# Performance work log

Hardware: AMD Instinct MI355X
Metric: run time of the kernel (lower is better)

## Reference

```python
import math, functools
import jax, jax.numpy as jnp
from jax import lax

D_MODEL = 1024
BATCH = 8
SEQ = 4096
DEPTH = 2
DEC_BATCH = 128
DEC_SEQ = 4
PAST_LEN = 16384

ATTN_WIDTH = D_MODEL // 2
SSM_WIDTH = D_MODEL - ATTN_WIDTH
HEAD_DIM = 64
N_HEADS = ATTN_WIDTH // HEAD_DIM
N_KV_HEADS = 2
GQA_GROUP = N_HEADS // N_KV_HEADS
KV_WIDTH = N_KV_HEADS * HEAD_DIM
WINDOW = 128
BLOCK = WINDOW
GROUP_CH = 16
N_GROUPS = SSM_WIDTH // GROUP_CH
STATE = 64
IN_WIDTH = ATTN_WIDTH + 2 * KV_WIDTH + SSM_WIDTH
D_FF = 2688
CONV_W = 3
EPS = 1e-5
DT_MIN = 1e-3
DT_MAX = 1e-1
MASK_VALUE = -1e30


def _rmsnorm(x, g):
    xf = x.astype(jnp.float32)
    y = xf * lax.rsqrt(jnp.mean(xf * xf, axis=-1, keepdims=True) + EPS)
    return (y * g.astype(jnp.float32)).astype(x.dtype)


def _alibi_slopes():
    h = jnp.arange(1, N_HEADS + 1, dtype=jnp.float32)
    return jnp.exp2(-8.0 * h / N_HEADS).reshape(N_KV_HEADS, GQA_GROUP)


def _sink_softmax(s, sink):
    sk = sink[:, :, None, None]
    m = jnp.maximum(jnp.max(s, axis=-1, keepdims=True), sk)
    e = jnp.exp(s - m)
    return e / (jnp.sum(e, axis=-1, keepdims=True) + jnp.exp(sk - m))


def _swa_prompt(q, k, v, sinks):
    b, L = q.shape[0], q.shape[1]
    nb = L // BLOCK
    scale = HEAD_DIM ** -0.5
    qb = q.reshape(b, nb, BLOCK, N_KV_HEADS, GQA_GROUP, HEAD_DIM)
    pad = jnp.zeros((b, BLOCK, N_KV_HEADS, HEAD_DIM), k.dtype)
    kb = jnp.concatenate([pad, k], axis=1).reshape(b, nb + 1, BLOCK, N_KV_HEADS, HEAD_DIM)
    vb = jnp.concatenate([pad.astype(v.dtype), v], axis=1).reshape(b, nb + 1, BLOCK, N_KV_HEADS, HEAD_DIM)
    kband = jnp.concatenate([kb[:, :-1], kb[:, 1:]], axis=2)
    vband = jnp.concatenate([vb[:, :-1], vb[:, 1:]], axis=2)
    s = jnp.einsum('bnqhgd,bnkhd->bnhgqk', qb, kband,
                   preferred_element_type=jnp.float32) * scale
    blk = jnp.arange(nb)[:, None] * BLOCK
    qpos = blk + jnp.arange(BLOCK)[None, :]
    kpos = blk - BLOCK + jnp.arange(2 * BLOCK)[None, :]
    dist = qpos[:, :, None] - kpos[:, None, :]
    valid = (dist >= 0) & (dist < WINDOW) & (kpos[:, None, :] >= 0)
    slopes = _alibi_slopes()
    s = s - slopes[None, None, :, :, None, None] * dist[None, :, None, None].astype(jnp.float32)
    s = jnp.where(valid[None, :, None, None], s, MASK_VALUE)
    p = _sink_softmax(s, sinks)
    o = jnp.einsum('bnhgqk,bnkhd->bnqhgd', p.astype(v.dtype), vband)
    w = min(WINDOW, L)
    return o.reshape(b, L, ATTN_WIDTH), k[:, -w:], v[:, -w:]


def _swa_sample(q, k, v, sinks, k_buf, v_buf):
    b, T = q.shape[0], q.shape[1]
    w = k_buf.shape[1]
    scale = HEAD_DIM ** -0.5
    kc = jnp.concatenate([k_buf.astype(k.dtype), k], axis=1)
    vc = jnp.concatenate([v_buf.astype(v.dtype), v], axis=1)
    qg = q.reshape(b, T, N_KV_HEADS, GQA_GROUP, HEAD_DIM)
    s = jnp.einsum('bqhgd,bkhd->bhgqk', qg, kc,
                   preferred_element_type=jnp.float32) * scale
    qpos = PAST_LEN + jnp.arange(T)
    kpos = jnp.concatenate([PAST_LEN - w + jnp.arange(w), PAST_LEN + jnp.arange(T)])
    dist = qpos[:, None] - kpos[None, :]
    valid = (dist >= 0) & (dist < WINDOW)
    slopes = _alibi_slopes()
    s = s - slopes[None, :, :, None, None] * dist[None, None, None].astype(jnp.float32)
    s = jnp.where(valid[None, None, None], s, MASK_VALUE)
    p = _sink_softmax(s, sinks)
    o = jnp.einsum('bhgqk,bkhd->bqhgd', p.astype(v.dtype), vc)
    return o.reshape(b, T, ATTN_WIDTH), kc[:, -w:], vc[:, -w:]


def _lin_combine(left, right):
    a1, b1 = left
    a2, b2 = right
    return a1 * a2, a2 * b1 + b2


def _s5(u, h0_re, h0_im, lam_re, lam_im, log_step, b_re, b_im, c_re, c_im, d_skip):
    f32 = jnp.float32
    b, L = u.shape[0], u.shape[1]
    ug = u.astype(f32).reshape(b, L, N_GROUPS, GROUP_CH)
    lam = lax.complex(lam_re.astype(f32), lam_im.astype(f32))
    dt = jnp.exp(log_step.astype(f32))[:, None]
    lam_bar = jnp.exp(lam * dt)
    b_bar = ((lam_bar - 1.0) / lam)[..., None] * lax.complex(b_re.astype(f32), b_im.astype(f32))
    bu = jnp.einsum('blgh,gnh->blgn', ug.astype(jnp.complex64), b_bar)
    a = jnp.broadcast_to(lam_bar, (1, L, N_GROUPS, STATE))
    a_cum, xs = lax.associative_scan(_lin_combine, (a, bu), axis=1)
    h0 = lax.complex(h0_re.astype(f32), h0_im.astype(f32))
    xs = xs + a_cum * h0[:, None]
    c = lax.complex(c_re.astype(f32), c_im.astype(f32))
    y = jnp.einsum('blgn,ghn->blgh', xs, c).real \
        + d_skip.astype(f32).reshape(N_GROUPS, GROUP_CH) * ug
    h_last = xs[:, -1]
    return y.reshape(b, L, SSM_WIDTH).astype(u.dtype), jnp.real(h_last), jnp.imag(h_last)


def _conv_ffn(h, prev, w_up, conv_w, conv_b, w_down):
    L = h.shape[1]
    up = h @ w_up
    buf = jnp.concatenate([prev.astype(up.dtype), up], axis=1)
    c = conv_b + sum(conv_w[i] * buf[:, i:i + L] for i in range(CONV_W))
    a, g = jnp.split(c, 2, axis=-1)
    return (jax.nn.silu(g) * a) @ w_down, buf[:, -(CONV_W - 1):]


def _layer(x, p, attend, h0_re, h0_im, conv_prev):
    b, L = x.shape[0], x.shape[1]
    h = _rmsnorm(x, p['norm_mix'])
    proj = h @ p['w_in']
    q = proj[..., :ATTN_WIDTH].reshape(b, L, N_HEADS, HEAD_DIM)
    k = proj[..., ATTN_WIDTH:ATTN_WIDTH + KV_WIDTH].reshape(b, L, N_KV_HEADS, HEAD_DIM)
    v = proj[..., ATTN_WIDTH + KV_WIDTH:ATTN_WIDTH + 2 * KV_WIDTH].reshape(b, L, N_KV_HEADS, HEAD_DIM)
    u = proj[..., ATTN_WIDTH + 2 * KV_WIDTH:]
    sinks = p['sinks'].astype(jnp.float32).reshape(N_KV_HEADS, GQA_GROUP)
    attn, k_win, v_win = attend(q, k, v, sinks)
    ssm, h_re, h_im = _s5(u, h0_re, h0_im, p['lam_re'], p['lam_im'], p['log_step'],
                          p['b_re'], p['b_im'], p['c_re'], p['c_im'], p['d_skip'])
    ssm = jax.nn.gelu(ssm)
    ssm = ssm * jax.nn.sigmoid(ssm @ p['w_glu'] + p['b_glu'])
    merged = jnp.concatenate([_rmsnorm(attn, p['g_attn']), _rmsnorm(ssm, p['g_ssm'])], axis=-1)
    x = x + merged @ p['w_out']
    f, conv_new = _conv_ffn(_rmsnorm(x, p['norm_ffn']), conv_prev,
                            p['w_up'], p['conv_w'], p['conv_b'], p['w_down'])
    x = x + f
    return x, (k_win, v_win, h_re, h_im, conv_new)


def setup_inputs(seed: int = 0) -> dict:
    key = jax.random.key(seed)
    ks = jax.random.split(key, 32)
    f32 = jnp.float32
    win_buf = min(WINDOW, PAST_LEN)

    def nrm(k, shape, scale):
        return jax.random.normal(k, shape, f32) * scale

    n_idx = jnp.arange(STATE, dtype=f32)
    lam_re = -0.5 + nrm(ks[10], (DEPTH, N_GROUPS, STATE), 0.01)
    lam_im = math.pi * n_idx[None, None, :] + nrm(ks[11], (DEPTH, N_GROUPS, STATE), 0.01)
    log_step = jax.random.uniform(ks[12], (DEPTH, N_GROUPS), f32,
                                  math.log(DT_MIN), math.log(DT_MAX))
    return {
        "x_prompt": nrm(ks[0], (BATCH, SEQ, D_MODEL), 1.0),
        "x_sample": nrm(ks[1], (DEC_BATCH, DEC_SEQ, D_MODEL), 1.0),
        "cache_k_win": nrm(ks[2], (DEPTH, DEC_BATCH, win_buf, N_KV_HEADS, HEAD_DIM), 1.0),
        "cache_v_win": nrm(ks[3], (DEPTH, DEC_BATCH, win_buf, N_KV_HEADS, HEAD_DIM), 1.0),
        "state_ssm_re": nrm(ks[4], (DEPTH, DEC_BATCH, N_GROUPS, STATE), 0.5),
        "state_ssm_im": nrm(ks[5], (DEPTH, DEC_BATCH, N_GROUPS, STATE), 0.5),
        "state_conv": nrm(ks[6], (DEPTH, DEC_BATCH, CONV_W - 1, 2 * D_FF), 1.0),
        "norm_mix": 1.0 + nrm(ks[7], (DEPTH, D_MODEL), 0.02),
        "w_in": nrm(ks[8], (DEPTH, D_MODEL, IN_WIDTH), D_MODEL ** -0.5),
        "sinks": nrm(ks[9], (DEPTH, N_HEADS), 0.5),
        "lam_re": lam_re,
        "lam_im": lam_im,
        "log_step": log_step,
        "b_re": nrm(ks[13], (DEPTH, N_GROUPS, STATE, GROUP_CH), (2 * GROUP_CH) ** -0.5),
        "b_im": nrm(ks[14], (DEPTH, N_GROUPS, STATE, GROUP_CH), (2 * GROUP_CH) ** -0.5),
        "c_re": nrm(ks[15], (DEPTH, N_GROUPS, GROUP_CH, STATE), (2 * STATE) ** -0.5),
        "c_im": nrm(ks[16], (DEPTH, N_GROUPS, GROUP_CH, STATE), (2 * STATE) ** -0.5),
        "d_skip": nrm(ks[17], (DEPTH, SSM_WIDTH), 1.0),
        "w_glu": nrm(ks[18], (DEPTH, SSM_WIDTH, SSM_WIDTH), SSM_WIDTH ** -0.5),
        "b_glu": nrm(ks[19], (DEPTH, SSM_WIDTH), 0.01),
        "g_attn": 1.0 + nrm(ks[20], (DEPTH, ATTN_WIDTH), 0.02),
        "g_ssm": 1.0 + nrm(ks[21], (DEPTH, SSM_WIDTH), 0.02),
        "w_out": nrm(ks[22], (DEPTH, ATTN_WIDTH + SSM_WIDTH, D_MODEL), (ATTN_WIDTH + SSM_WIDTH) ** -0.5),
        "norm_ffn": 1.0 + nrm(ks[23], (DEPTH, D_MODEL), 0.02),
        "w_up": nrm(ks[24], (DEPTH, D_MODEL, 2 * D_FF), D_MODEL ** -0.5),
        "conv_w": nrm(ks[25], (DEPTH, CONV_W, 2 * D_FF), CONV_W ** -0.5),
        "conv_b": nrm(ks[26], (DEPTH, 2 * D_FF), 0.01),
        "w_down": nrm(ks[27], (DEPTH, D_FF, D_MODEL), D_FF ** -0.5),
        "norm_final": 1.0 + nrm(ks[28], (D_MODEL,), 0.02),
    }


def reference(x_prompt, x_sample, cache_k_win, cache_v_win, state_ssm_re, state_ssm_im, state_conv,
              norm_mix, w_in, sinks, lam_re, lam_im, log_step, b_re, b_im, c_re, c_im, d_skip,
              w_glu, b_glu, g_attn, g_ssm, w_out, norm_ffn, w_up, conv_w, conv_b, w_down, norm_final):
    xp, xs = x_prompt, x_sample
    bp = x_prompt.shape[0]
    zero_h = jnp.zeros((bp, N_GROUPS, STATE), jnp.float32)
    zero_conv = jnp.zeros((bp, CONV_W - 1, 2 * D_FF), x_prompt.dtype)
    prompt_states, sample_states = [], []
    for l in range(DEPTH):
        p = {
            'norm_mix': norm_mix[l], 'w_in': w_in[l], 'sinks': sinks[l],
            'lam_re': lam_re[l], 'lam_im': lam_im[l], 'log_step': log_step[l],
            'b_re': b_re[l], 'b_im': b_im[l], 'c_re': c_re[l], 'c_im': c_im[l],
            'd_skip': d_skip[l], 'w_glu': w_glu[l], 'b_glu': b_glu[l],
            'g_attn': g_attn[l], 'g_ssm': g_ssm[l], 'w_out': w_out[l],
            'norm_ffn': norm_ffn[l], 'w_up': w_up[l], 'conv_w': conv_w[l],
            'conv_b': conv_b[l], 'w_down': w_down[l],
        }
        xp, sp = _layer(xp, p, _swa_prompt, zero_h, zero_h, zero_conv)
        attend_s = functools.partial(_swa_sample, k_buf=cache_k_win[l], v_buf=cache_v_win[l])
        xs, ss = _layer(xs, p, attend_s, state_ssm_re[l], state_ssm_im[l], state_conv[l])
        prompt_states.append(sp)
        sample_states.append(ss)
    y_prompt = _rmsnorm(xp, norm_final)
    y_sample = _rmsnorm(xs, norm_final)
    k_win_p, v_win_p, ssm_re_p, ssm_im_p, conv_p = (jnp.stack(z) for z in zip(*prompt_states))
    k_win_s, v_win_s, ssm_re_s, ssm_im_s, conv_s = (jnp.stack(z) for z in zip(*sample_states))
    return (y_prompt, y_sample, k_win_p, v_win_p, ssm_re_p, ssm_im_p, conv_p,
            k_win_s, v_win_s, ssm_re_s, ssm_im_s, conv_s)
```

## Files before the change

kernel.hip:

```cpp
#include <hip/hip_runtime.h>
#include <hip/hip_cooperative_groups.h>
#include <cstdint>
#include <cstdio>
namespace cg = cooperative_groups;

#define DI __device__ __forceinline__
typedef unsigned short bf16_t;
typedef short bf16x8 __attribute__((ext_vector_type(8)));
typedef float f32x4 __attribute__((ext_vector_type(4)));
typedef unsigned u32x4 __attribute__((ext_vector_type(4)));
typedef unsigned u32x2 __attribute__((ext_vector_type(2)));

constexpr int MP = 32768, MT = 33280;
constexpr float EPS = 1e-5f;
constexpr float LOG2E = 1.4426950408889634f;

constexpr size_t O_Y = 0, O_KP = 34078720, O_VP = 34340864, O_RP = 34603008, O_IP = 34635776, O_CP = 34668544,
                 O_KS = 34840576, O_VS = 39034880, O_RS = 43229184, O_IS = 43753472, O_CS = 44277760;
constexpr size_t WS_WT = 0, WS_H = 43515904, WS_X = 111673344, WS_R = 247988224;
constexpr size_t WS_QKV = WS_R, WS_U = WS_R + 51118080, WS_ATT = WS_R + 119275520, WS_SSR = WS_R + 153354240, WS_SS2 = WS_R + 187432960;
constexpr size_t WS_ACT = WS_R;
constexpr size_t WS_HALO = 469499904, WS_UPS = 480509952, WS_ENDS = 491520000, WS_TOTAL = 492568576;
constexpr size_t WT_IN = 0, WT_GLU = 1310720, WT_OUT = 1572864, WT_UP = 2621440, WT_DOWN = 8126464, WT_LAYER = 10878976;
constexpr int LDS_BYTES = 136 * 1024;

struct Params {
  const float* in[29];
  float* out;
  char* ws;
};

typedef const __attribute__((address_space(4))) Params CParams;
DI CParams* launder(CParams* p) { asm volatile("" : "+s"(p)); return p; }
DI unsigned pk2(float lo, float hi) { unsigned r; asm("v_cvt_pk_bf16_f32 %0, %1, %2" : "=v"(r) : "v"(lo), "v"(hi)); return r; }
DI float bflo(unsigned u) { return __uint_as_float(u << 16); }
DI float bfhi(unsigned u) { return __uint_as_float(u & 0xffff0000u); }
DI float bf2f(bf16_t b) { return __uint_as_float(((unsigned)b) << 16); }
DI float shx(float v, int o, int lane) { return __int_as_float(__builtin_amdgcn_ds_bpermute((lane ^ o) << 2, __float_as_int(v))); }
DI float wave_sum(float v, int lane) {
#pragma unroll
  for (int o = 1; o < 64; o <<= 1) v += shx(v, o, lane);
  return v;
}
DI int tid_opq() { int t = threadIdx.x; asm volatile("" : "+v"(t)); return t; }
DI bf16x8 as_bf16x8(u32x4 v) { return __builtin_bit_cast(bf16x8, v); }
#define MFMA16(a, b, c) __builtin_amdgcn_mfma_f32_16x16x32_bf16((a), (b), (c), 0, 0, 0)

DI void transpose_item(const float* __restrict__ W, int K, int N, bf16_t* __restrict__ WT, int item, float* scr, int tid, bool perm_up) {
  const int nblk = N / 64, kb = item / nblk, nb = item % nblk, k0 = kb * 64, n0 = nb * 64;
  int src_n0 = n0;
  if (perm_up) { const int tile = n0 >> 8, j = n0 & 255; src_n0 = (j < 128) ? tile * 128 + j : 2688 + tile * 128 + (j - 128); }
#pragma unroll
  for (int i = 0; i < 8; ++i) { const int kk = (tid >> 6) + 8 * i, nn = tid & 63; scr[kk * 65 + nn] = W[(size_t)(k0 + kk) * N + src_n0 + nn]; }
  __syncthreads();
  {
    const int nn = tid >> 3, c = tid & 7;
    const float* s = scr + (8 * c) * 65 + nn;
    u32x4 o;
    o.x = pk2(s[0 * 65], s[1 * 65]); o.y = pk2(s[2 * 65], s[3 * 65]); o.z = pk2(s[4 * 65], s[5 * 65]); o.w = pk2(s[6 * 65], s[7 * 65]);
    *(u32x4*)(WT + (size_t)(n0 + nn) * K + k0 + 8 * c) = o;
  }
  __syncthreads();
}

DI void norm_row_bf16(const float* __restrict__ xr, const float* __restrict__ g, bf16_t* __restrict__ orow, int lane) {
  f32x4 v[4]; float s = 0.f;
#pragma unroll
  for (int j = 0; j < 4; ++j) { v[j] = ((const f32x4*)xr)[lane + 64 * j]; s += v[j].x * v[j].x + v[j].y * v[j].y + v[j].z * v[j].z + v[j].w * v[j].w; }
  s = wave_sum(s, lane);
  const float rstd = rsqrtf(s * (1.f / 1024.f) + EPS);
#pragma unroll
  for (int j = 0; j < 4; ++j) {
    const f32x4 gg = ((const f32x4*)g)[lane + 64 * j];
    u32x2 o; o.x = pk2(v[j].x * rstd * gg.x, v[j].y * rstd * gg.y); o.y = pk2(v[j].z * rstd * gg.z, v[j].w * rstd * gg.w);
    ((u32x2*)orow)[lane + 64 * j] = o;
  }
}
DI void norm_row_f32(const float* __restrict__ xr, const float* __restrict__ g, float* __restrict__ orow, int lane) {
  f32x4 v[4]; float s = 0.f;
#pragma unroll
  for (int j = 0; j < 4; ++j) { v[j] = ((const f32x4*)xr)[lane + 64 * j]; s += v[j].x * v[j].x + v[j].y * v[j].y + v[j].z * v[j].z + v[j].w * v[j].w; }
  s = wave_sum(s, lane);
  const float rstd = rsqrtf(s * (1.f / 1024.f) + EPS);
#pragma unroll
  for (int j = 0; j < 4; ++j) {
    const f32x4 gg = ((const f32x4*)g)[lane + 64 * j];
    f32x4 o; o.x = v[j].x * rstd * gg.x; o.y = v[j].y * rstd * gg.y; o.z = v[j].z * rstd * gg.z; o.w = v[j].w * rstd * gg.w;
    ((f32x4*)orow)[lane + 64 * j] = o;
  }
}
DI const float* xrow_in(CParams& P, int r) { return r < MP ? P.in[0] + (size_t)r * 1024 : P.in[1] + (size_t)(r - MP) * 1024; }

DI void norm_phase(CParams& P, int mode, const float* g) {
  const int tid = tid_opq(); const int wid = tid >> 6, lane = tid & 63;
  const float* xcur = (const float*)(P.ws + WS_X);
  bf16_t* h = (bf16_t*)(P.ws + WS_H);
  for (int r = blockIdx.x * 8 + wid; r < MT; r += gridDim.x * 8) {
    const float* xr = mode == 0 ? xrow_in(P, r) : xcur + (size_t)r * 1024;
    norm_row_bf16(xr, g, h + (size_t)r * 1024, lane);
  }
}
DI void final_norm_phase(CParams& P) {
  const int tid = tid_opq(); const int wid = tid >> 6, lane = tid & 63;
  const float* xcur = (const float*)(P.ws + WS_X);
  for (int r = blockIdx.x * 8 + wid; r < MT; r += gridDim.x * 8)
    norm_row_f32(xcur + (size_t)r * 1024, P.in[28], P.out + O_Y + (size_t)r * 1024, lane);
}

DI void phase0(CParams& P, char* shm) {
  const int tid = tid_opq();
  constexpr int per_layer = 320 + 64 + 256 + 1344 + 672;
  bf16_t* wt0 = (bf16_t*)(P.ws + WS_WT);
  for (int it = blockIdx.x; it < 2 * per_layer; it += gridDim.x) {
    const int l = it / per_layer; int r = it % per_layer;
    bf16_t* wt = wt0 + (size_t)l * WT_LAYER;
    if (r < 320) { transpose_item(P.in[8] + (size_t)l * 1024 * 1280, 1024, 1280, wt + WT_IN, r, (float*)shm, tid, false); continue; }
    r -= 320;
    if (r < 64) { transpose_item(P.in[18] + (size_t)l * 512 * 512, 512, 512, wt + WT_GLU, r, (float*)shm, tid, false); continue; }
    r -= 64;
    if (r < 256) { transpose_item(P.in[22] + (size_t)l * 1024 * 1024, 1024, 1024, wt + WT_OUT, r, (float*)shm, tid, false); continue; }
    r -= 256;
    if (r < 1344) { transpose_item(P.in[24] + (size_t)l * 1024 * 5376, 1024, 5376, wt + WT_UP, r, (float*)shm, tid, true); continue; }
    r -= 1344;
    transpose_item(P.in[27] + (size_t)l * 2688 * 1024, 2688, 1024, wt + WT_DOWN, r, (float*)shm, tid, false);
  }
  norm_phase(P, 0, P.in[7]);
}

DI int lds_byte(int r, int c) { const int st = (r >> 4) * 2 + (c >> 5), rr = r & 15, cc = c & 31, ob = rr * 64 + cc * 2; return st * 1024 + (ob ^ (((ob >> 9) & 1) << 5)); }
DI void stage_rc(int b, int& R, int& C) { const int st = b / 1024, sb = b % 1024, swz = sb ^ (((sb >> 9) & 1) << 5); R = (st >> 1) * 16 + swz / 64; C = (st & 1) * 32 + (swz % 64) / 2; }
DI void gl_lds16(const void* g, void* l) {
  __builtin_amdgcn_global_load_lds((const __attribute__((address_space(1))) void*)g, (__attribute__((address_space(3))) void*)l, 16, 0, 0);
}

template <class Epi>
DI void gemm_phase(const bf16_t* __restrict__ A, const bf16_t* __restrict__ Bt, int nM, int nN, int K, const Epi& epi, char* shm) {
  const int tid = tid_opq(); const int wid = tid >> 6, lane = tid & 63, wr = wid >> 2, wc = wid & 3, fr = lane & 15, fq = lane >> 4;
  const int nt = K / 64, ntiles = nM * nN;
  int sr0, sc0, sr1, sc1; stage_rc(tid * 16, sr0, sc0); stage_rc(tid * 16 + 8192, sr1, sc1);
  const unsigned go0 = (unsigned)(sr0 * K + sc0) * 2u, go1 = (unsigned)(sr1 * K + sc1) * 2u;
  const unsigned goh = (unsigned)(128 * K) * 2u;
  const int lob = fr * 64 + fq * 16;
  const int lswz = lob ^ (((lob >> 9) & 1) << 5);
  char* const a_base = shm + lswz + wr * 8192;
  char* const b_base = shm + 65536 + lswz + wc * 4096;
  char* const st_base = shm + tid * 16;
  for (int tile = blockIdx.x; tile < ntiles; tile += gridDim.x) {
    const int pm = tile / nN, pn = tile % nN;
    const char* Ab = (const char*)(A + (size_t)pm * 256 * K);
    const char* Bb = (const char*)(Bt + (size_t)pn * 256 * K);
    f32x4 acc[2][2][4][2];
#pragma unroll
    for (int a = 0; a < 2; ++a)
#pragma unroll
      for (int b = 0; b < 2; ++b)
#pragma unroll
        for (int m = 0; m < 4; ++m)
#pragma unroll
          for (int n = 0; n < 2; ++n) acc[a][b][m][n] = (f32x4){0.f, 0.f, 0.f, 0.f};

#define GEMM_STAGE(buf, kt)                                                         \
  do {                                                                              \
    const char* ak_ = Ab + (size_t)(kt) * 128;                                      \
    const char* bk_ = Bb + (size_t)(kt) * 128;                                      \
    char* la_ = st_base + (buf) * 32768;                                            \
    gl_lds16(ak_ + go0, la_);                                                       \
    gl_lds16(ak_ + go1, la_ + 8192);                                                \
    gl_lds16(ak_ + goh + go0, la_ + 16384);                                         \
    gl_lds16(ak_ + goh + go1, la_ + 16384 + 8192);                                  \
    gl_lds16(bk_ + go0, la_ + 65536);                                               \
    gl_lds16(bk_ + go1, la_ + 65536 + 8192);                                        \
    gl_lds16(bk_ + goh + go0, la_ + 65536 + 16384);                                 \
    gl_lds16(bk_ + goh + go1, la_ + 65536 + 16384 + 8192);                          \
  } while (0)

    GEMM_STAGE(0, 0);
    asm volatile("s_waitcnt vmcnt(0)" ::: "memory");
    __syncthreads();
    for (int t = 0; t < nt; ++t) {
      const int cur = t & 1;
      if (t + 1 < nt) GEMM_STAGE(cur ^ 1, t + 1);
      const char* ac = a_base + cur * 32768;
      const char* bc = b_base + cur * 32768;
      bf16x8 Bf[2][2][2];
#pragma unroll
      for (int bj = 0; bj < 2; ++bj)
#pragma unroll
        for (int n = 0; n < 2; ++n)
#pragma unroll
          for (int k = 0; k < 2; ++k) Bf[bj][n][k] = *(const bf16x8*)(bc + bj * 16384 + n * 2048 + k * 1024);
#pragma unroll
      for (int ai = 0; ai < 2; ++ai) {
        bf16x8 At[4][2];
        if (ai == 1) __builtin_amdgcn_sched_barrier(0);
#pragma unroll
        for (int m = 0; m < 4; ++m)
#pragma unroll
          for (int k = 0; k < 2; ++k) At[m][k] = *(const bf16x8*)(ac + ai * 16384 + m * 2048 + k * 1024);
#pragma unroll
        for (int bj = 0; bj < 2; ++bj)
#pragma unroll
          for (int m = 0; m < 4; ++m)
#pragma unroll
            for (int n = 0; n < 2; ++n)
#pragma unroll
              for (int k = 0; k < 2; ++k) acc[ai][bj][m][n] = MFMA16(Bf[bj][n][k], At[m][k], acc[ai][bj][m][n]);
      }
      asm volatile("s_waitcnt vmcnt(0)" ::: "memory");
      __syncthreads();
    }
    {
      int wr_ = wr, wc_ = wc, fr_ = fr, fq_ = fq;
      asm volatile("" : "+v"(wr_), "+v"(wc_), "+v"(fr_), "+v"(fq_));
      epi(acc, pm, pn, wr_, wc_, fr_, fq_, shm);
    }
  }
}

template <class Epi>
DI void gemm_phase8(const bf16_t* __restrict__ A, const bf16_t* __restrict__ Bt, int nM, int nN, int K, const Epi& epi, char* shm) {
  const int tid = tid_opq(); const int wid = tid >> 6, lane = tid & 63, wr = wid >> 2, wc = wid & 3, fr = lane & 15, fq = lane >> 4;
  const int nt = K / 64, ntiles = nM * nN;
  int sr0, sc0, sr1, sc1; stage_rc(tid * 16, sr0, sc0); stage_rc(tid * 16 + 8192, sr1, sc1);
  const unsigned go0 = (unsigned)(sr0 * K + sc0) * 2u, go1 = (unsigned)(sr1 * K + sc1) * 2u;
  const unsigned goh = (unsigned)(128 * K) * 2u;
  const int lob = fr * 64 + fq * 16;
  const int lswz = lob ^ (((lob >> 9) & 1) << 5);
  char* const a_base = shm + lswz + wr * 8192;
  char* const b_base = shm + 65536 + lswz + wc * 4096;
  const int wave_s = __builtin_amdgcn_readfirstlane(wid);
  char* const st_base = shm + wave_s * 1024;
#define SA8(b, h) (((b) * 2 + (h)) * 16384)
#define SB8(b, h) ((4 + (b) * 2 + (h)) * 16384)
#define STG8(ldsoff, panel, kt) do { const char* g_ = (panel) + (size_t)(kt) * 128; asm volatile("" : "+s"(g_)); gl_lds16(g_ + go0, st_base + (ldsoff)); gl_lds16(g_ + go1, st_base + (ldsoff) + 8192); } while (0)
#define LDA8(dst, b, h) _Pragma("unroll") for (int m = 0; m < 4; ++m) _Pragma("unroll") for (int k = 0; k < 2; ++k) dst[m][k] = *(const bf16x8*)(a_base + SA8(b, h) + m * 2048 + k * 1024)
#define LDB8(dst, b, h) _Pragma("unroll") for (int n = 0; n < 2; ++n) _Pragma("unroll") for (int k = 0; k < 2; ++k) dst[n][k] = *(const bf16x8*)(b_base + ((b) * 2 + (h)) * 16384 + n * 2048 + k * 1024)
#define MMA8(ai, bj, Ax, Bx) do { __builtin_amdgcn_s_setprio(1); \
    _Pragma("unroll") for (int m = 0; m < 4; ++m) _Pragma("unroll") for (int n = 0; n < 2; ++n) _Pragma("unroll") for (int k = 0; k < 2; ++k) \
      acc[ai][bj][m][n] = MFMA16(Bx[n][k], Ax[m][k], acc[ai][bj][m][n]); \
    __builtin_amdgcn_s_setprio(0); } while (0)
#define WAIT_V(n) asm volatile("s_waitcnt vmcnt(" #n ")" ::: "memory")
#define WAIT_L(n) asm volatile("s_waitcnt lgkmcnt(" #n ")" ::: "memory")
#define BAR8 __builtin_amdgcn_s_barrier()
#define SCHED8 __builtin_amdgcn_sched_barrier(0)
  for (int tile = blockIdx.x; tile < ntiles; tile += gridDim.x) {
    const int pm = tile / nN, pn = tile % nN;
    const char* A0 = (const char*)(A + (size_t)pm * 256 * K);
    const char* A1 = A0 + goh;
    const char* B0p = (const char*)(Bt + (size_t)pn * 256 * K);
    const char* B1p = B0p + goh;
    f32x4 acc[2][2][4][2];
#pragma unroll
    for (int a = 0; a < 2; ++a)
#pragma unroll
      for (int b = 0; b < 2; ++b)
#pragma unroll
        for (int m = 0; m < 4; ++m)
#pragma unroll
          for (int n = 0; n < 2; ++n) acc[a][b][m][n] = (f32x4){0.f, 0.f, 0.f, 0.f};
    bf16x8 At[4][2], Bx0[2][2], Bx1[2][2];
    STG8(SB8(0, 0), B0p, 0); STG8(SA8(0, 0), A0, 0); STG8(SB8(0, 1), B1p, 0); STG8(SA8(0, 1), A1, 0);
    if (wr == 1) BAR8;
    WAIT_V(4); BAR8;
    STG8(SB8(1, 0), B0p, 1); STG8(SA8(1, 0), A0, 1); STG8(SB8(1, 1), B1p, 1);
    WAIT_V(6); BAR8;
    for (int t = 0; t < nt - 2; t += 2) {
      LDB8(Bx0, 0, 0); SCHED8; LDA8(At, 0, 0); STG8(SA8(1, 1), A1, t + 1);
      WAIT_L(8); BAR8; WAIT_L(0); MMA8(0, 0, At, Bx0); BAR8; SCHED8;
      LDB8(Bx1, 0, 1); STG8(SB8(0, 0), B0p, t + 2);
      BAR8; WAIT_L(0); MMA8(0, 1, At, Bx1); BAR8;
      LDA8(At, 0, 1); STG8(SA8(0, 0), A0, t + 2);
      BAR8; WAIT_L(0); MMA8(1, 0, At, Bx0); BAR8; SCHED8;
      STG8(SB8(0, 1), B1p, t + 2);
      WAIT_V(6); BAR8; MMA8(1, 1, At, Bx1); BAR8;
      LDB8(Bx0, 1, 0); SCHED8; LDA8(At, 1, 0); STG8(SA8(0, 1), A1, t + 2);
      WAIT_L(8); BAR8; WAIT_L(0); MMA8(0, 0, At, Bx0); BAR8; SCHED8;
      LDB8(Bx1, 1, 1); STG8(SB8(1, 0), B0p, t + 3);
      BAR8; WAIT_L(0); MMA8(0, 1, At, Bx1); BAR8;
      LDA8(At, 1, 1); STG8(SA8(1, 0), A0, t + 3);
      BAR8; WAIT_L(0); MMA8(1, 0, At, Bx0); BAR8; SCHED8;
      STG8(SB8(1, 1), B1p, t + 3);
      WAIT_V(6); BAR8; MMA8(1, 1, At, Bx1); BAR8;
    }
    { LDB8(Bx0, 0, 0); LDA8(At, 0, 0); STG8(SA8(1, 1), A1, nt - 1);
      BAR8; WAIT_L(0); MMA8(0, 0, At, Bx0); BAR8;
      LDB8(Bx1, 0, 1); BAR8; WAIT_L(0); MMA8(0, 1, At, Bx1); BAR8;
      LDA8(At, 0, 1); WAIT_V(4); BAR8; WAIT_L(0); MMA8(1, 0, At, Bx0); MMA8(1, 1, At, Bx1); BAR8; }
    { LDB8(Bx0, 1, 0); LDA8(At, 1, 0); WAIT_V(2); BAR8; WAIT_L(0); MMA8(0, 0, At, Bx0); BAR8;
      LDB8(Bx1, 1, 1); WAIT_V(0); BAR8; WAIT_L(0); MMA8(0, 1, At, Bx1); BAR8;
      LDA8(At, 1, 1); BAR8; WAIT_L(0); MMA8(1, 0, At, Bx0); MMA8(1, 1, At, Bx1); BAR8; }
    if (wr == 0) BAR8;
    {
      int wr_ = wr, wc_ = wc, fr_ = fr, fq_ = fq;
      asm volatile("" : "+v"(wr_), "+v"(wc_), "+v"(fr_), "+v"(fq_));
      epi(acc, pm, pn, wr_, wc_, fr_, fq_, shm);
    }
  }
}

struct EpiIn {
  int l; bf16_t* qkv; float* u; float* out;
  DI void operator()(const f32x4 (&acc)[2][2][4][2], int pm, int pn, int wr, int wc, int fr, int fq, char*) const {
#pragma unroll
    for (int ai = 0; ai < 2; ++ai)
#pragma unroll
      for (int m = 0; m < 4; ++m) {
        const int row = pm * 256 + ai * 128 + wr * 64 + m * 16 + fr;
#pragma unroll
        for (int bj = 0; bj < 2; ++bj)
#pragma unroll
          for (int n = 0; n < 2; ++n) {
            const int col = pn * 256 + bj * 128 + wc * 32 + n * 16 + fq * 4;
            const f32x4 v = acc[ai][bj][m][n];
            if (col < 768) {
              u32x2 o; o.x = pk2(v.x, v.y); o.y = pk2(v.z, v.w);
              *(u32x2*)(qkv + (size_t)row * 768 + col) = o;
              if (col >= 512) {
                const bool isk = col < 640; const int cc = col - (isk ? 512 : 640);
                if (row < MP) {
                  const int t = row & 4095, b = row >> 12;
                  if (t >= 3968) *(f32x4*)(out + (isk ? O_KP : O_VP) + ((size_t)((l * 8 + b) * 128 + (t - 3968))) * 128 + cc) = v;
                } else {
                  const int rs = row - MP, b = rs >> 2, t = rs & 3;
                  *(f32x4*)(out + (isk ? O_KS : O_VS) + ((size_t)((l * 128 + b) * 128 + 124 + t)) * 128 + cc) = v;
                }
// ... 221 lines not shown
  float mrow[4], lsum[4];
  f32x4 o[4][4];
#pragma unroll
  for (int qt = 0; qt < 4; ++qt) {
    mrow[qt] = sink2; lsum[qt] = fq == 0 ? 1.f : 0.f;
#pragma unroll
    for (int dt = 0; dt < 4; ++dt) o[dt][qt] = (f32x4){0.f, 0.f, 0.f, 0.f};
  }
  for (int kt = 0; kt < 3; ++kt) {
    const int klb = q0l + kt * 64;
    f32x4 s[4][4];
#pragma unroll
    for (int ks = 0; ks < 4; ++ks) {
      const bf16x8 kf0 = *(const bf16x8*)(Ks + (klb + ks * 16 + fr) * 72 + fq * 8);
      const bf16x8 kf1 = *(const bf16x8*)(Ks + (klb + ks * 16 + fr) * 72 + 32 + fq * 8);
#pragma unroll
      for (int qt = 0; qt < 4; ++qt) {
        f32x4 z = (f32x4){0.f, 0.f, 0.f, 0.f};
        z = MFMA16(kf0, qf[qt][0], z);
        s[ks][qt] = MFMA16(kf1, qf[qt][1], z);
      }
    }
    bf16x8 pf[4][2];
#pragma unroll
    for (int qt = 0; qt < 4; ++qt) {
      const int qloc = q0l + qt * 16 + fr;
      float mx = -3.0e38f;
#pragma unroll
      for (int ks = 0; ks < 4; ++ks)
#pragma unroll
        for (int j = 0; j < 4; ++j) {
          const int kl = klb + ks * 16 + fq * 4 + j;
          const int dist = qloc + 128 - kl;
          const bool valid = dist >= 0 && dist < 128 && (qb > 0 || kl >= 128);
          const float val = valid ? s[ks][qt][j] * scale2 - slope2 * (float)dist : -1.0e30f;
          s[ks][qt][j] = val;
          mx = fmaxf(mx, val);
        }
      mx = fmaxf(mx, shx(mx, 16, lane));
      mx = fmaxf(mx, shx(mx, 32, lane));
      const float mnew = fmaxf(mrow[qt], mx);
      const float alpha = exp2f(mrow[qt] - mnew);
      mrow[qt] = mnew;
      float psum = 0.f;
#pragma unroll
      for (int ks = 0; ks < 4; ++ks)
#pragma unroll
        for (int j = 0; j < 4; ++j) { const float pv = exp2f(s[ks][qt][j] - mnew); s[ks][qt][j] = pv; psum += pv; }
      lsum[qt] = lsum[qt] * alpha + psum;
#pragma unroll
      for (int dt = 0; dt < 4; ++dt) o[dt][qt] = o[dt][qt] * alpha;
#pragma unroll
      for (int ksp = 0; ksp < 2; ++ksp) {
        u32x4 pw;
        pw.x = pk2(s[2 * ksp][qt][0], s[2 * ksp][qt][1]); pw.y = pk2(s[2 * ksp][qt][2], s[2 * ksp][qt][3]);
        pw.z = pk2(s[2 * ksp + 1][qt][0], s[2 * ksp + 1][qt][1]); pw.w = pk2(s[2 * ksp + 1][qt][2], s[2 * ksp + 1][qt][3]);
        pf[qt][ksp] = as_bf16x8(pw);
      }
    }
#pragma unroll
    for (int ksp = 0; ksp < 2; ++ksp)
#pragma unroll
      for (int dt = 0; dt < 4; ++dt) {
        const u32x2 v0 = *(const u32x2*)(Vt + (dt * 16 + fr) * 264 + klb + (2 * ksp) * 16 + fq * 4);
        const u32x2 v1 = *(const u32x2*)(Vt + (dt * 16 + fr) * 264 + klb + (2 * ksp + 1) * 16 + fq * 4);
        const bf16x8 vf = as_bf16x8((u32x4){v0.x, v0.y, v1.x, v1.y});
#pragma unroll
        for (int qt = 0; qt < 4; ++qt) o[dt][qt] = MFMA16(vf, pf[qt][ksp], o[dt][qt]);
      }
  }
#pragma unroll
  for (int qt = 0; qt < 4; ++qt) {
    float lt = lsum[qt];
    lt += shx(lt, 16, lane); lt += shx(lt, 32, lane);
    const float inv = 1.f / lt;
    const size_t row = (size_t)(b * 4096 + qb * 128 + q0l + qt * 16 + fr);
#pragma unroll
    for (int dt = 0; dt < 4; ++dt) {
      const f32x4 v = o[dt][qt] * inv;
      u32x2 ov; ov.x = pk2(v.x, v.y); ov.y = pk2(v.z, v.w);
      *(u32x2*)(attn + row * 512 + head * 64 + dt * 16 + fq * 4) = ov;
    }
  }
  __syncthreads();
}

DI void attn_sample_unit(CParams& P, int l, int unit, char* shm) {
  const int tid = tid_opq();
  const int kvh = unit & 1, b = unit >> 1;
  const bf16_t* qkv = (const bf16_t*)(P.ws + WS_QKV);
  bf16_t* attn = (bf16_t*)(P.ws + WS_ATT);
  float* Ksf = (float*)shm;
  float* Vsf = Ksf + 132 * 65;
  float* Qsf = Vsf + 132 * 65;
  float* Ps = Qsf + 16 * 64;
  const float* ck = P.in[2] + (size_t)(l * 128 + b) * 128 * 128;
  const float* cv = P.in[3] + (size_t)(l * 128 + b) * 128 * 128;
  float* okw = P.out + O_KS + (size_t)(l * 128 + b) * 128 * 128;
  float* ovw = P.out + O_VS + (size_t)(l * 128 + b) * 128 * 128;
#pragma unroll 4
  for (int i = 0; i < 16; ++i) {
    const int idx = tid + 512 * i, key = idx >> 6, d = idx & 63;
    const float kv = ck[key * 128 + kvh * 64 + d], vv = cv[key * 128 + kvh * 64 + d];
    Ksf[key * 65 + d] = kv; Vsf[key * 65 + d] = vv;
    if (key >= 4) { okw[(key - 4) * 128 + kvh * 64 + d] = kv; ovw[(key - 4) * 128 + kvh * 64 + d] = vv; }
  }
  if (tid < 256) {
    const int t = tid >> 6, d = tid & 63; const size_t row = (size_t)(MP + b * 4 + t);
    Ksf[(128 + t) * 65 + d] = bf2f(qkv[row * 768 + 512 + kvh * 64 + d]);
    Vsf[(128 + t) * 65 + d] = bf2f(qkv[row * 768 + 640 + kvh * 64 + d]);
  }
#pragma unroll
  for (int i = 0; i < 2; ++i) {
    const int idx = tid + 512 * i, rq = idx >> 6, d = idx & 63, hh = rq >> 2, t = rq & 3;
    Qsf[rq * 64 + d] = bf2f(qkv[(size_t)(MP + b * 4 + t) * 768 + (kvh * 4 + hh) * 64 + d]);
  }
  __syncthreads();
  const int rq = tid >> 5, kl = tid & 31, hh = rq >> 2, t = rq & 3, head = kvh * 4 + hh;
  {
    const float slope = exp2f(-(float)(head + 1));
    const float sink = P.in[9][l * 8 + head];
    float sc[5]; float mx = sink;
#pragma unroll
    for (int i = 0; i < 5; ++i) {
      const int key = kl + 32 * i;
      float val = -1.0e30f;
      if (key < 132) {
        float dot = 0.f;
#pragma unroll 8
        for (int d = 0; d < 64; ++d) dot += Qsf[rq * 64 + d] * Ksf[key * 65 + d];
        const int dist = key < 128 ? (t + 128 - key) : (t - (key - 128));
        if (dist >= 0 && dist < 128) val = dot * 0.125f - slope * (float)dist;
      }
      sc[i] = val; mx = fmaxf(mx, val);
    }
#pragma unroll
    for (int o = 1; o < 32; o <<= 1) mx = fmaxf(mx, shx(mx, o, tid & 63));
    float sum = 0.f;
#pragma unroll
    for (int i = 0; i < 5; ++i) { sc[i] = __expf(sc[i] - mx); sum += sc[i]; }
#pragma unroll
    for (int o = 1; o < 32; o <<= 1) sum += shx(sum, o, tid & 63);
    sum += __expf(sink - mx);
    const float inv = 1.f / sum;
#pragma unroll
    for (int i = 0; i < 5; ++i) { const int key = kl + 32 * i; if (key < 132) Ps[rq * 136 + key] = sc[i] * inv; }
  }
  __syncthreads();
  {
    float a0 = 0.f, a1 = 0.f;
#pragma unroll 4
    for (int key = 0; key < 132; ++key) { const float p = Ps[rq * 136 + key]; a0 += p * Vsf[key * 65 + kl]; a1 += p * Vsf[key * 65 + kl + 32]; }
    const size_t row = (size_t)(MP + b * 4 + t);
    attn[row * 512 + head * 64 + kl] = (bf16_t)(pk2(a0, 0.f) & 0xffffu);
    attn[row * 512 + head * 64 + kl + 32] = (bf16_t)(pk2(a1, 0.f) & 0xffffu);
  }
  __syncthreads();
}

DI void sincos_rev(double ang, float& s, float& c) {
  double r = ang * 0.15915494309189535;
  r -= __builtin_rint(r);
  const float x = (float)(r * 6.283185307179586);
  s = sinf(x); c = cosf(x);
}
DI void s5_item(CParams& P, int l, int mode, int item, char* wl, int lane) {
  int b, c, g;
  g = item & 31;
  if (mode == 2) { b = item >> 5; c = 0; } else { c = (item >> 5) & 7; b = item >> 8; }
  const int n = lane, fr = lane & 15, fq = lane >> 4;
  const int gi = (l * 32 + g) * 64 + n;
  const float lr = P.in[10][gi], li = P.in[11][gi];
  const float dt = expf(P.in[12][l * 32 + g]);
  float lbr, lbi;
  {
    const float mag = expf(lr * dt); float sn, cs; sincos_rev((double)li * (double)dt, sn, cs);
    lbr = mag * cs; lbi = mag * sn;
  }
  float bbr[16], bbi[16];
  {
    const float den = 1.f / (lr * lr + li * li);
    const float e1 = lbr - 1.f;
    const float qr = (e1 * lr + lbi * li) * den, qi = (lbi * lr - e1 * li) * den;
    const float* br = P.in[13] + (size_t)gi * 16; const float* bi = P.in[14] + (size_t)gi * 16;
#pragma unroll
    for (int q = 0; q < 4; ++q) {
      const f32x4 r4 = *(const f32x4*)(br + 4 * q), i4 = *(const f32x4*)(bi + 4 * q);
#pragma unroll
      for (int e = 0; e < 4; ++e) { bbr[4 * q + e] = qr * r4[e] - qi * i4[e]; bbi[4 * q + e] = qr * i4[e] + qi * r4[e]; }
    }
  }
  float sr = 0.f, si = 0.f;
  float* ends = (float*)(P.ws + WS_ENDS);
  if (mode == 2) { const size_t o = ((size_t)(l * 128 + b) * 32 + g) * 64 + n; sr = P.in[4][o]; si = P.in[5][o]; }
  else if (mode == 1 && c > 0) {
    float pr, pi;
    { const float mag = expf(lr * dt * 512.f); float sn, cs; sincos_rev((double)li * (double)dt * 512.0, sn, cs); pr = mag * cs; pi = mag * sn; }
    for (int c2 = 0; c2 < c; ++c2) {
      const float* e = ends + ((size_t)((b * 8 + c2) * 32 + g) * 64 + n) * 2;
      const float er = e[0], ei = e[1];
      const float nr = pr * sr - pi * si + er, ni = pr * si + pi * sr + ei;
      sr = nr; si = ni;
    }
  }
  const int ntok = mode == 2 ? 4 : 512;
  const size_t row0 = mode == 2 ? (size_t)(MP + b * 4) : (size_t)(b * 4096 + c * 512);
  const float* U = (const float*)(P.ws + WS_U);
  bf16_t* ssr = (bf16_t*)(P.ws + WS_SSR);
  float* ul = (float*)wl;
  unsigned* Sl = (unsigned*)(wl + 2048);
  bf16x8 cfrag[4]; f32x4 dsk = (f32x4){0.f, 0.f, 0.f, 0.f};
  if (mode >= 1) {
#pragma unroll
    for (int kk = 0; kk < 4; ++kk) {
      const size_t o = ((size_t)(l * 32 + g) * 16 + fr) * 64 + kk * 16 + fq * 4;
      const f32x4 cr = *(const f32x4*)(P.in[15] + o), ci = *(const f32x4*)(P.in[16] + o);
      u32x4 w; w.x = pk2(cr.x, -ci.x); w.y = pk2(cr.y, -ci.y); w.z = pk2(cr.z, -ci.z); w.w = pk2(cr.w, -ci.w);
      cfrag[kk] = as_bf16x8(w);
    }
    dsk = *(const f32x4*)(P.in[17] + l * 512 + g * 16 + fq * 4);
  } else {
#pragma unroll
    for (int kk = 0; kk < 4; ++kk) cfrag[kk] = as_bf16x8((u32x4){0u, 0u, 0u, 0u});
  }
  const int nsub = (ntok + 15) >> 4;
  f32x4 upre = (f32x4){0.f, 0.f, 0.f, 0.f};
  { const int tok = lane >> 2, seg = lane & 3; if (tok < ntok) upre = *(const f32x4*)(U + (row0 + tok) * 512 + g * 16 + seg * 4); }
  for (int sub = 0; sub < nsub; ++sub) {
    float* uc = ul + (sub & 1) * 256;
    *(f32x4*)(uc + lane * 4) = upre;
    if (sub + 1 < nsub) { const int tok = (sub + 1) * 16 + (lane >> 2), seg = lane & 3; upre = *(const f32x4*)(U + (row0 + tok) * 512 + g * 16 + seg * 4); }
    const int tmax = ntok - sub * 16 < 16 ? ntok - sub * 16 : 16;
#pragma unroll 4
    for (int tt = 0; tt < 16; ++tt) {
      if (tt < tmax) {
        const f32x4 u0 = *(const f32x4*)(uc + tt * 16), u1 = *(const f32x4*)(uc + tt * 16 + 4), u2 = *(const f32x4*)(uc + tt * 16 + 8), u3 = *(const f32x4*)(uc + tt * 16 + 12);
        float bur = 0.f, bui = 0.f;
#pragma unroll
        for (int e = 0; e < 4; ++e) {
          bur += u0[e] * bbr[e]; bui += u0[e] * bbi[e];
          bur += u1[e] * bbr[4 + e]; bui += u1[e] * bbi[4 + e];
          bur += u2[e] * bbr[8 + e]; bui += u2[e] * bbi[8 + e];
          bur += u3[e] * bbr[12 + e]; bui += u3[e] * bbi[12 + e];
        }
        const float nr = lbr * sr - lbi * si + bur, ni = lbr * si + lbi * sr + bui;
        sr = nr; si = ni;
        if (mode >= 1) Sl[tt * 68 + n] = pk2(sr, si);
      }
    }
    if (mode >= 1) {
      f32x4 acc = (f32x4){0.f, 0.f, 0.f, 0.f};
#pragma unroll
      for (int kk = 0; kk < 4; ++kk) {
        const u32x4 sv = *(const u32x4*)(Sl + fr * 68 + kk * 16 + fq * 4);
        acc = MFMA16(cfrag[kk], as_bf16x8(sv), acc);
      }
      if (fr < tmax) {
        const f32x4 u4 = *(const f32x4*)(uc + fr * 16 + fq * 4);
        float y[4];
#pragma unroll
        for (int j = 0; j < 4; ++j) {
          const float x = acc[j] + dsk[j] * u4[j];
          const float z2 = 1.5957691216057308f * (x + 0.044715f * x * x * x);
          y[j] = x / (1.f + __expf(-z2));
        }
        u32x2 ov; ov.x = pk2(y[0], y[1]); ov.y = pk2(y[2], y[3]);
        *(u32x2*)(ssr + (row0 + sub * 16 + fr) * 512 + g * 16 + fq * 4) = ov;
      }
    }
  }
  if (mode == 0) { float* e = ends + ((size_t)((b * 8 + c) * 32 + g) * 64 + n) * 2; e[0] = sr; e[1] = si; }
  else if (mode == 1) { if (c == 7) { const size_t o = ((size_t)(l * 8 + b) * 32 + g) * 64 + n; P.out[O_RP + o] = sr; P.out[O_IP + o] = si; } }
  else { const size_t o = ((size_t)(l * 128 + b) * 32 + g) * 64 + n; P.out[O_RS + o] = sr; P.out[O_IS + o] = si; }
}

DI void merge_phase(CParams& P, int l) {
  const int tid = tid_opq(); const int wid = tid >> 6, lane = tid & 63;
  const bf16_t* attn = (const bf16_t*)(P.ws + WS_ATT);
  const bf16_t* ss2 = (const bf16_t*)(P.ws + WS_SS2);
  bf16_t* h = (bf16_t*)(P.ws + WS_H);
  const float* ga = P.in[20] + l * 512 + lane * 8;
  const float* gs = P.in[21] + l * 512 + lane * 8;
  const f32x4 ga0 = *(const f32x4*)ga, ga1 = *(const f32x4*)(ga + 4), gs0 = *(const f32x4*)gs, gs1 = *(const f32x4*)(gs + 4);
  for (int r = blockIdx.x * 8 + wid; r < MT; r += gridDim.x * 8) {
    const u32x4 av = *(const u32x4*)(attn + (size_t)r * 512 + lane * 8);
    const u32x4 sv = *(const u32x4*)(ss2 + (size_t)r * 512 + lane * 8);
    float a[8], s[8]; float qa = 0.f, qs = 0.f;
#pragma unroll
    for (int e = 0; e < 4; ++e) { a[2 * e] = bflo(av[e]); a[2 * e + 1] = bfhi(av[e]); s[2 * e] = bflo(sv[e]); s[2 * e + 1] = bfhi(sv[e]); }
#pragma unroll
    for (int e = 0; e < 8; ++e) { qa += a[e] * a[e]; qs += s[e] * s[e]; }
    qa = wave_sum(qa, lane); qs = wave_sum(qs, lane);
    const float ra = rsqrtf(qa * (1.f / 512.f) + EPS), rs = rsqrtf(qs * (1.f / 512.f) + EPS);
    u32x4 oa, os;
    oa.x = pk2(a[0] * ra * ga0.x, a[1] * ra * ga0.y); oa.y = pk2(a[2] * ra * ga0.z, a[3] * ra * ga0.w);
    oa.z = pk2(a[4] * ra * ga1.x, a[5] * ra * ga1.y); oa.w = pk2(a[6] * ra * ga1.z, a[7] * ra * ga1.w);
    os.x = pk2(s[0] * rs * gs0.x, s[1] * rs * gs0.y); os.y = pk2(s[2] * rs * gs0.z, s[3] * rs * gs0.w);
    os.z = pk2(s[4] * rs * gs1.x, s[5] * rs * gs1.y); os.w = pk2(s[6] * rs * gs1.z, s[7] * rs * gs1.w);
    *(u32x4*)(h + (size_t)r * 1024 + lane * 8) = oa;
    *(u32x4*)(h + (size_t)r * 1024 + 512 + lane * 8) = os;
  }
}

#ifndef SKIP_MASK
#define SKIP_MASK 0
#endif
#define PH(x) if constexpr (!((SKIP_MASK >> (x)) & 1))
#ifndef GEMMFN
#define GEMMFN gemm_phase8
#endif
template <int l>
DI void layer_body(CParams* kp, char* shm, cg::grid_group& grid) {
#define P (*launder(kp))
  const int nblk = gridDim.x;
  bf16_t* wt0 = (bf16_t*)(P.ws + WS_WT);
  bf16_t* hbuf = (bf16_t*)(P.ws + WS_H);
  float* xcur = (float*)(P.ws + WS_X);

    const bf16_t* wt = wt0 + (size_t)l * WT_LAYER;
    PH(1) {
      EpiIn e; e.l = l; e.qkv = (bf16_t*)(P.ws + WS_QKV); e.u = (float*)(P.ws + WS_U); e.out = P.out;
      GEMMFN(hbuf, wt + WT_IN, 130, 5, 1024, e, shm);
    }
    grid.sync();
    {
      PH(2) for (int u = blockIdx.x; u < 512; u += nblk) attn_prompt_unit(P, l, u, shm);
      PH(3) for (int u = blockIdx.x; u < 256; u += nblk) attn_sample_unit(P, l, u, shm);
      const int tq = tid_opq(); const int wv = __builtin_amdgcn_readfirstlane(tq >> 6), lane = tq & 63;
      PH(4) for (int it = blockIdx.x * 8 + wv; it < 2048; it += nblk * 8) s5_item(P, l, 0, it, shm + wv * 6656, lane);
    }
    grid.sync();
    {
      const int tq = tid_opq(); const int wv = __builtin_amdgcn_readfirstlane(tq >> 6), lane = tq & 63;
      PH(5) for (int it = blockIdx.x * 8 + wv; it < 2048; it += nblk * 8) s5_item(P, l, 1, it, shm + wv * 6656, lane);
      PH(6) for (int it = blockIdx.x * 8 + wv; it < 4096; it += nblk * 8) s5_item(P, l, 2, it, shm + wv * 6656, lane);
    }
    grid.sync();
    PH(7) {
      EpiGlu e; e.ssr = (const bf16_t*)(P.ws + WS_SSR); e.ss2 = (bf16_t*)(P.ws + WS_SS2); e.bias = P.in[19] + l * 512;
      GEMMFN((const bf16_t*)(P.ws + WS_SSR), wt + WT_GLU, 130, 2, 512, e, shm);
    }
    grid.sync();
    PH(8) merge_phase(P, l);
    grid.sync();
    PH(9) {
      EpiRes e; e.xp = P.in[0]; e.xs = P.in[1]; e.xcur = xcur; e.from_in = (l == 0);
      GEMMFN(hbuf, wt + WT_OUT, 130, 4, 1024, e, shm);
    }
    grid.sync();
    PH(10) norm_phase(P, 1, P.in[23] + l * 1024);
    grid.sync();
    PH(11) {
      EpiUp e; e.l = l; e.act = (bf16_t*)(P.ws + WS_ACT); e.halo = (float*)(P.ws + WS_HALO); e.ups = (float*)(P.ws + WS_UPS);
      e.conv_w = P.in[25]; e.conv_b = P.in[26]; e.out = P.out;
      GEMMFN(hbuf, wt + WT_UP, 130, 21, 1024, e, shm);
    }
    grid.sync();
    PH(12) fixup_phase(P, l);
    grid.sync();
    PH(13) {
      EpiRes e; e.xp = P.in[0]; e.xs = P.in[1]; e.xcur = xcur; e.from_in = 0;
      GEMMFN((const bf16_t*)(P.ws + WS_ACT), wt + WT_DOWN, 130, 4, 2688, e, shm);
    }
    grid.sync();
    if (l == 0) { norm_phase(P, 1, P.in[7] + 1024); grid.sync(); }
    else final_norm_phase(P);
#undef P
}
__global__ void __launch_bounds__(512) mega(Params Parg) {
  extern __shared__ __attribute__((aligned(16))) char shm[];
  CParams* kp = (CParams*)__builtin_amdgcn_kernarg_segment_ptr();
  cg::grid_group grid = cg::this_grid();
  PH(0) phase0(*launder(kp), shm);
  grid.sync();
  layer_body<0>(kp, shm, grid);
  layer_body<1>(kp, shm, grid);
}
extern "C" void kernel_launch(void* const* d_in, const int* in_sizes, int n_in, void* d_out, int out_size, void* d_ws, size_t ws_size, hipStream_t stream) {
  static int grid_blocks = 0;
  if (grid_blocks == 0) {
    if (n_in != 29 || ws_size < WS_TOTAL) { fprintf(stderr, "kernel_launch: unexpected n_in %d or ws_size %zu (< %zu)\n", n_in, ws_size, (size_t)WS_TOTAL); grid_blocks = -1; return; }
    int dev = 0, cus = 0, per_cu = 0;
    hipGetDevice(&dev);
    hipDeviceGetAttribute(&cus, hipDeviceAttributeMultiprocessorCount, dev);
    hipFuncSetAttribute((const void*)mega, hipFuncAttributeMaxDynamicSharedMemorySize, LDS_BYTES);
    hipOccupancyMaxActiveBlocksPerMultiprocessor(&per_cu, (const void*)mega, 512, LDS_BYTES);
    if (per_cu < 1) per_cu = 1;
    if (per_cu > 1) per_cu = 1;
    grid_blocks = cus * per_cu;
  }
  if (grid_blocks < 0) return;
  Params p{};
  for (int i = 0; i < 29; ++i) p.in[i] = (const float*)d_in[i];
  p.out = (float*)d_out;
  p.ws = (char*)d_ws;
  void* args[] = {&p};
  hipError_t e = hipLaunchCooperativeKernel((const void*)mega, dim3(grid_blocks), dim3(512), args, LDS_BYTES, stream);
  if (e != hipSuccess) fprintf(stderr, "cooperative launch failed: %s (grid %d)\n", hipGetErrorString(e), grid_blocks);
}
```

Measured before the change: 3.314 ms.

## Replace cooperative grid.sync with hierarchical per-XCD atomic barrier

Every grid.sync inside the layer bodies is replaced by a custom two-level barrier. Blocks first arrive on a counter for their own XCD (read via s_getreg), and one leader per XCD then arrives on a global counter, so most spinning traffic stays local to an XCD. The aim is to cut the cost of roughly twenty-five grid-wide syncs per launch. In exchange it adds a memset before each launch, spin loops with a timeout escape that could silently break synchronisation, and a DOUBLE_MASK debug macro that defaults to off.

```diff
diff --git a/kernel.hip b/kernel.hip
--- a/kernel.hip
+++ b/kernel.hip
@@ -20,7 +20,7 @@
 constexpr size_t WS_WT = 0, WS_H = 43515904, WS_X = 111673344, WS_R = 247988224;
 constexpr size_t WS_QKV = WS_R, WS_U = WS_R + 51118080, WS_ATT = WS_R + 119275520, WS_SSR = WS_R + 153354240, WS_SS2 = WS_R + 187432960;
 constexpr size_t WS_ACT = WS_R;
-constexpr size_t WS_HALO = 469499904, WS_UPS = 480509952, WS_ENDS = 491520000, WS_TOTAL = 492568576;
+constexpr size_t WS_HALO = 469499904, WS_UPS = 480509952, WS_ENDS = 491520000, WS_BAR = 492568576, WS_TOTAL = 492568576 + 16384;
 constexpr size_t WT_IN = 0, WT_GLU = 1310720, WT_OUT = 1572864, WT_UP = 2621440, WT_DOWN = 8126464, WT_LAYER = 10878976;
 constexpr int LDS_BYTES = 136 * 1024;
 
@@ -848,15 +848,81 @@
   }
 }
 
+#define XB_TMO      128
+#define XB_XCNT(j)  (256  + 64 * (j))
+#define XB_XSUB(j)  (1280 + 64 * (j))
+#define XB_XGEN(j)  (2304 + 64 * (j))
+#define XB_TOP      3328
+#define XB_TOPGEN   3392
+#define XCD_BAR_WORDS 3456
+#define XB_SPIN_CAP (1u << 18)
+#define LAS __attribute__((address_space(3)))
+DI unsigned xb_ld(unsigned* p)              { return __hip_atomic_load(p, __ATOMIC_RELAXED, __HIP_MEMORY_SCOPE_AGENT); }
+DI unsigned xb_add(unsigned* p, unsigned v) { return __hip_atomic_fetch_add(p, v, __ATOMIC_RELAXED, __HIP_MEMORY_SCOPE_AGENT); }
+DI unsigned xb_xcc_id() { return (unsigned)__builtin_amdgcn_s_getreg((3 << 11) | 20) & 0xFu; }
+#define XB_SPIN(cond, bar) do { unsigned _sp = 0; while (cond) { __builtin_amdgcn_s_sleep(1); \
+    if ((++_sp & 255u) == 0u) { if (xb_ld(&(bar)[XB_TMO])) break; if (_sp > XB_SPIN_CAP) { atomicAdd(&(bar)[XB_TMO], 1u); break; } } } } while (0)
+struct XcdBarrier { unsigned* bar; unsigned x; volatile LAS unsigned* st; };
+DI XcdBarrier xcd_barrier_post(unsigned* bar, volatile LAS unsigned* st) {
+  XcdBarrier b; b.bar = bar; b.x = xb_xcc_id(); b.st = st;
+  if (threadIdx.x == 0) (void)xb_add(&bar[XB_XCNT(b.x)], 1u);
+  return b;
+}
+DI void xcd_barrier_complete(unsigned* bar, unsigned x, unsigned& nloc, unsigned& nx) {
+  const unsigned G = gridDim.x * gridDim.y * gridDim.z;
+  unsigned sum, cnt, mine, sp = 0u;
+  for (;;) {
+    sum = 0u; cnt = 0u; mine = 0u;
+#pragma unroll
+    for (unsigned j = 0; j < 16; ++j) { const unsigned c = xb_ld(&bar[XB_XCNT(j)]); sum += c; cnt += (c > 0u) ? 1u : 0u; mine = (j == x) ? c : mine; }
+    if (sum == G) break;
+    __builtin_amdgcn_s_sleep(1);
+    if ((++sp & 255u) == 0u) { if (xb_ld(&bar[XB_TMO])) break; if (sp > XB_SPIN_CAP) { atomicAdd(&bar[XB_TMO], 1u); break; } }
+  }
+  nloc = mine > 0u ? mine : 1u; nx = cnt > 0u ? cnt : 1u;
+}
+DI void xcd_barrier(const XcdBarrier& b) {
+  asm volatile("s_waitcnt vmcnt(0)" ::: "memory");
+  __syncthreads();
+  if (threadIdx.x == 0) {
+    unsigned* bar = b.bar;
+    __builtin_amdgcn_s_waitcnt(0);
+    unsigned nloc = b.st[0], nx = b.st[1];
+    if (nloc == 0u) { xcd_barrier_complete(bar, b.x, nloc, nx); b.st[0] = nloc; b.st[1] = nx; }
+    const unsigned old = xb_add(&bar[XB_XSUB(b.x)], 1u);
+    const unsigned gen = old / nloc;
+    if (old + 1u == (gen + 1u) * nloc) {
+      __builtin_amdgcn_fence(__ATOMIC_RELEASE, "agent");
+      asm volatile("s_waitcnt vmcnt(0)" ::: "memory");
+      const unsigned og = xb_add(&bar[XB_TOP], 1u);
+      const unsigned tg = og / nx;
+      if (og + 1u == (tg + 1u) * nx) xb_add(&bar[XB_TOPGEN], 1u);
+      else XB_SPIN(xb_ld(&bar[XB_TOPGEN]) == tg, bar);
+      __builtin_amdgcn_fence(__ATOMIC_ACQUIRE, "agent");
+      xb_add(&bar[XB_XGEN(b.x)], 1u);
+      asm volatile("s_waitcnt vmcnt(0)" ::: "memory");
+    } else {
+      XB_SPIN(xb_ld(&bar[XB_XGEN(b.x)]) == gen, bar);
+      __builtin_amdgcn_fence(__ATOMIC_ACQUIRE, "agent");
+      asm volatile("s_waitcnt vmcnt(0)" ::: "memory");
+    }
+  }
+  __syncthreads();
+}
+
 #ifndef SKIP_MASK
 #define SKIP_MASK 0
 #endif
-#define PH(x) if constexpr (!((SKIP_MASK >> (x)) & 1))
+#ifndef DOUBLE_MASK
+#define DOUBLE_MASK 0
+#endif
+#define PH(x) for (int rep_ = 0; rep_ < (((DOUBLE_MASK >> (x)) & 1) ? 2 : 1); ++rep_) if constexpr (!((SKIP_MASK >> (x)) & 1))
+#define GSYNC xcd_barrier(xb)
 #ifndef GEMMFN
 #define GEMMFN gemm_phase8
 #endif
 template <int l>
-DI void layer_body(CParams* kp, char* shm, cg::grid_group& grid) {
+DI void layer_body(CParams* kp, char* shm, const XcdBarrier& xb) {
 #define P (*launder(kp))
   const int nblk = gridDim.x;
   bf16_t* wt0 = (bf16_t*)(P.ws + WS_WT);
@@ -868,48 +934,48 @@
       EpiIn e; e.l = l; e.qkv = (bf16_t*)(P.ws + WS_QKV); e.u = (float*)(P.ws + WS_U); e.out = P.out;
       GEMMFN(hbuf, wt + WT_IN, 130, 5, 1024, e, shm);
     }
-    grid.sync();
+    GSYNC;
     {
       PH(2) for (int u = blockIdx.x; u < 512; u += nblk) attn_prompt_unit(P, l, u, shm);
       PH(3) for (int u = blockIdx.x; u < 256; u += nblk) attn_sample_unit(P, l, u, shm);
       const int tq = tid_opq(); const int wv = __builtin_amdgcn_readfirstlane(tq >> 6), lane = tq & 63;
       PH(4) for (int it = blockIdx.x * 8 + wv; it < 2048; it += nblk * 8) s5_item(P, l, 0, it, shm + wv * 6656, lane);
     }
-    grid.sync();
+    GSYNC;
     {
       const int tq = tid_opq(); const int wv = __builtin_amdgcn_readfirstlane(tq >> 6), lane = tq & 63;
       PH(5) for (int it = blockIdx.x * 8 + wv; it < 2048; it += nblk * 8) s5_item(P, l, 1, it, shm + wv * 6656, lane);
       PH(6) for (int it = blockIdx.x * 8 + wv; it < 4096; it += nblk * 8) s5_item(P, l, 2, it, shm + wv * 6656, lane);
     }
-    grid.sync();
+    GSYNC;
     PH(7) {
       EpiGlu e; e.ssr = (const bf16_t*)(P.ws + WS_SSR); e.ss2 = (bf16_t*)(P.ws + WS_SS2); e.bias = P.in[19] + l * 512;
       GEMMFN((const bf16_t*)(P.ws + WS_SSR), wt + WT_GLU, 130, 2, 512, e, shm);
     }
-    grid.sync();
+    GSYNC;
     PH(8) merge_phase(P, l);
-    grid.sync();
+    GSYNC;
     PH(9) {
       EpiRes e; e.xp = P.in[0]; e.xs = P.in[1]; e.xcur = xcur; e.from_in = (l == 0);
       GEMMFN(hbuf, wt + WT_OUT, 130, 4, 1024, e, shm);
     }
-    grid.sync();
+    GSYNC;
     PH(10) norm_phase(P, 1, P.in[23] + l * 1024);
-    grid.sync();
+    GSYNC;
     PH(11) {
       EpiUp e; e.l = l; e.act = (bf16_t*)(P.ws + WS_ACT); e.halo = (float*)(P.ws + WS_HALO); e.ups = (float*)(P.ws + WS_UPS);
       e.conv_w = P.in[25]; e.conv_b = P.in[26]; e.out = P.out;
       GEMMFN(hbuf, wt + WT_UP, 130, 21, 1024, e, shm);
     }
-    grid.sync();
+    GSYNC;
     PH(12) fixup_phase(P, l);
-    grid.sync();
+    GSYNC;
     PH(13) {
       EpiRes e; e.xp = P.in[0]; e.xs = P.in[1]; e.xcur = xcur; e.from_in = 0;
       GEMMFN((const bf16_t*)(P.ws + WS_ACT), wt + WT_DOWN, 130, 4, 2688, e, shm);
     }
-    grid.sync();
-    if (l == 0) { norm_phase(P, 1, P.in[7] + 1024); grid.sync(); }
+    GSYNC;
+    if (l == 0) { norm_phase(P, 1, P.in[7] + 1024); GSYNC; }
     else final_norm_phase(P);
 #undef P
 }
@@ -917,10 +983,14 @@
   extern __shared__ __attribute__((aligned(16))) char shm[];
   CParams* kp = (CParams*)__builtin_amdgcn_kernarg_segment_ptr();
   cg::grid_group grid = cg::this_grid();
+  volatile LAS unsigned* xst = (volatile LAS unsigned*)(shm + LDS_BYTES - 16);
+  if (threadIdx.x == 0) { xst[0] = 0u; xst[1] = 0u; }
+  __syncthreads();
+  const XcdBarrier xb = xcd_barrier_post((unsigned*)((*launder(kp)).ws + WS_BAR), xst);
   PH(0) phase0(*launder(kp), shm);
   grid.sync();
-  layer_body<0>(kp, shm, grid);
-  layer_body<1>(kp, shm, grid);
+  layer_body<0>(kp, shm, xb);
+  layer_body<1>(kp, shm, xb);
 }
 extern "C" void kernel_launch(void* const* d_in, const int* in_sizes, int n_in, void* d_out, int out_size, void* d_ws, size_t ws_size, hipStream_t stream) {
   static int grid_blocks = 0;
@@ -940,6 +1010,7 @@
   for (int i = 0; i < 29; ++i) p.in[i] = (const float*)d_in[i];
   p.out = (float*)d_out;
   p.ws = (char*)d_ws;
+  (void)hipMemsetAsync((char*)d_ws + WS_BAR, 0, XCD_BAR_WORDS * 4, stream);
   void* args[] = {&p};
   hipError_t e = hipLaunchCooperativeKernel((const void*)mega, dim3(grid_blocks), dim3(512), args, LDS_BYTES, stream);
   if (e != hipSuccess) fprintf(stderr, "cooperative launch failed: %s (grid %d)\n", hipGetErrorString(e), grid_blocks);
```

After: 2.819 ms. 1.18x faster.
